# Kernel optimization log

Hardware: AMD Instinct MI355X
Metric: run time of the kernel (lower is better)

The kernel has to match this reference:

```python
import jax, jax.numpy as jnp
from jax import lax

D_MODEL = 1024
BATCH = 8
SEQ = 2048
DEPTH = 1
DEC_BATCH = 128
DEC_SEQ = 4
PAST_LEN = 16384

N_META = 16
D_MIX = D_MODEL
D_TM = D_MIX // 2
TM_HEAD = 64
TM_HEADS = D_TM // TM_HEAD
DECAY_RANK = 64
AAA_RANK = 64
GATE_RANK = 128
D_TM_PROJ = 3 * D_TM + DECAY_RANK + AAA_RANK + GATE_RANK
D_LRU = D_MIX - D_TM
LRU_BLOCKS = 8
LRU_BLOCK = D_LRU // LRU_BLOCKS
LRU_CONV_W = 4
LRU_C = 8.0
D_IN_PROJ = D_TM_PROJ + 2 * D_LRU
D_FF = 3 * D_MODEL
FFN_CONV_W = 3
EPS = 1e-6
GN_EPS = 64e-5


def _rms(x, g):
    xf = x.astype(jnp.float32)
    y = xf * lax.rsqrt(jnp.mean(xf * xf, -1, keepdims=True) + EPS)
    return (y * g.astype(jnp.float32)).astype(x.dtype)


def _causal_dwconv(x, buf, w, b):
    width = w.shape[0]
    seq = x.shape[1]
    xc = jnp.concatenate([buf.astype(x.dtype), x], axis=1)
    y = b + xc[:, 0:seq] * w[0]
    for j in range(1, width):
        y = y + xc[:, j:j + seq] * w[j]
    return y.astype(x.dtype), xc[:, seq:]


def _rwkv7(u, shift_buf, s0, mu, w0, w_up, a0, a_up, g_up, k_k, k_a, r_k, gn_g, gn_b):
    f32 = jnp.float32
    bsz, seq = u.shape[0], u.shape[1]
    prev = jnp.concatenate([shift_buf[:, None].astype(u.dtype), u[:, :-1]], axis=1)
    um = (u + (prev - u) * mu).astype(f32)
    cuts = [D_TM, 2 * D_TM, 3 * D_TM, 3 * D_TM + DECAY_RANK, 3 * D_TM + DECAY_RANK + AAA_RANK]
    r, k, v, xw, xa, xg = jnp.split(um, cuts, axis=-1)
    w_log = -jax.nn.softplus(-(w0 + jnp.tanh(xw) @ w_up)) - 0.5
    decay = jnp.exp(-jnp.exp(w_log))
    a = jax.nn.sigmoid(a0 + xa @ a_up)
    g = jax.nn.sigmoid(xg) @ g_up
    kk = k * k_k
    k = k * (1.0 + (a - 1.0) * k_a)
    heads = lambda t: t.astype(f32).reshape(bsz, seq, TM_HEADS, TM_HEAD)
    rh, kh, vh, dh, ah, kkh = map(heads, (r, k, v, decay, a, kk))
    kkh = kkh * lax.rsqrt(jnp.maximum(jnp.sum(kkh * kkh, -1, keepdims=True), 1e-24))

    def step(s, inp):
        r_t, d_t, k_t, v_t, kk_t, a_t = inp
        s_kk = jnp.einsum('bhvk,bhk->bhv', s, kk_t)
        s = (s * d_t[:, :, None, :]
             - s_kk[..., None] * (kk_t * a_t)[:, :, None, :]
             + v_t[..., None] * k_t[:, :, None, :])
        return s, jnp.einsum('bhvk,bhk->bhv', s, r_t)

    xs = tuple(jnp.moveaxis(t, 1, 0) for t in (rh, dh, kh, vh, kkh, ah))
    s_new, ys = lax.scan(step, s0.astype(f32), xs)
    y = jnp.moveaxis(ys, 0, 1)
    mean = jnp.mean(y, -1, keepdims=True)
    var = jnp.mean(jnp.square(y - mean), -1, keepdims=True)
    y = ((y - mean) * lax.rsqrt(var + GN_EPS)).reshape(bsz, seq, D_TM) * gn_g + gn_b
    bonus = (jnp.sum(rh * kh * r_k, -1, keepdims=True) * vh).reshape(bsz, seq, D_TM)
    out = (y + bonus) * g
    return out.astype(u.dtype), u[:, -1], s_new


def _rglru(xb, gate, conv_buf, h0, pos, conv_w, conv_b, wa, ba, wx, bx, lam, out_g):
    f32 = jnp.float32
    bsz, seq = xb.shape[0], xb.shape[1]
    xc, new_buf = _causal_dwconv(xb, conv_buf, conv_w, conv_b)
    xcf = xc.astype(f32)
    blocks = xcf.reshape(bsz, seq, LRU_BLOCKS, LRU_BLOCK)
    r_g = jax.nn.sigmoid(jnp.einsum('blhi,hij->blhj', blocks, wa).reshape(bsz, seq, D_LRU) + ba)
    i_g = jax.nn.sigmoid(jnp.einsum('blhi,hij->blhj', blocks, wx).reshape(bsz, seq, D_LRU) + bx)
    log_a = -LRU_C * r_g * jax.nn.softplus(-lam.astype(f32))
    a = jnp.exp(log_a)
    mult = jnp.where((pos == 0)[None, :, None], 1.0, jnp.sqrt(-jnp.expm1(2.0 * log_a)))
    b = xcf * i_g * mult
    b = b.at[:, 0].add(a[:, 0] * h0.astype(f32))

    def comb(l, r):
        return (l[0] * r[0], r[0] * l[1] + r[1])

    _, h = lax.associative_scan(comb, (a, b), axis=1)
    y = _rms(h * jax.nn.gelu(gate.astype(f32)), out_g)
    return y.astype(xb.dtype), new_buf, h[:, -1]


def _layer(x, pos, tm_shift, tm_wkv, lru_conv, lru_h, ffn_conv, w):
    (norm1_g, w_in, tm_mu, tm_w0, tm_w_up, tm_a0, tm_a_up, tm_g_up, tm_k_k, tm_k_a, tm_r_k,
     tm_gn_g, tm_gn_b, lru_conv_w, lru_conv_b, lru_wa, lru_ba, lru_wx, lru_bx, lru_lambda,
     lru_out_g, w_out, norm2_g, ffn_w_up, ffn_w_gate, ffn_conv_w, ffn_conv_b, ffn_w_down) = w
    xn = _rms(x, norm1_g)
    u = jnp.einsum('bld,de->ble', xn, w_in)
    u_tm, u_lx, u_lg = jnp.split(u, [D_TM_PROJ, D_TM_PROJ + D_LRU], axis=-1)
    y_tm, new_shift, new_wkv = _rwkv7(u_tm, tm_shift, tm_wkv, tm_mu, tm_w0, tm_w_up, tm_a0, tm_a_up,
                                      tm_g_up, tm_k_k, tm_k_a, tm_r_k, tm_gn_g, tm_gn_b)
    y_lru, new_lconv, new_h = _rglru(u_lx, u_lg, lru_conv, lru_h, pos, lru_conv_w, lru_conv_b,
                                     lru_wa, lru_ba, lru_wx, lru_bx, lru_lambda, lru_out_g)
    x = x + jnp.einsum('ble,ed->bld', jnp.concatenate([y_tm, y_lru], axis=-1), w_out)
    xn = _rms(x, norm2_g)
    up = jnp.einsum('bld,df->blf', xn, ffn_w_up)
    upc, new_fconv = _causal_dwconv(up, ffn_conv, ffn_conv_w, ffn_conv_b)
    hid = jax.nn.gelu(upc) * jnp.einsum('bld,df->blf', xn, ffn_w_gate)
    x = x + jnp.einsum('blf,fd->bld', hid, ffn_w_down)
    return x, (new_shift, new_wkv, new_lconv, new_h, new_fconv)


def setup_inputs(seed: int = 0) -> dict:
    key = jax.random.key(seed)
    ks = iter(jax.random.split(key, 48))
    nrm = lambda shape, scale: scale * jax.random.normal(next(ks), shape, jnp.float32)
    uni = lambda shape, lo, hi: jax.random.uniform(next(ks), shape, jnp.float32, lo, hi)
    a_init = uni((DEPTH, D_LRU), 0.9, 0.999) ** (1.0 / LRU_C)
    lam = jnp.log(a_init) - jnp.log1p(-a_init)
    return {
        'x_prompt': nrm((BATCH, SEQ, D_MODEL), 1.0),
        'x_sample': nrm((DEC_BATCH, DEC_SEQ, D_MODEL), 1.0),
        'state_tm_shift': nrm((DEPTH, DEC_BATCH, D_TM_PROJ), 1.0),
        'state_tm_wkv': nrm((DEPTH, DEC_BATCH, TM_HEADS, TM_HEAD, TM_HEAD), 0.1),
        'state_lru_conv': nrm((DEPTH, DEC_BATCH, LRU_CONV_W - 1, D_LRU), 1.0),
        'state_lru_h': nrm((DEPTH, DEC_BATCH, D_LRU), 0.5),
        'state_ffn_conv': nrm((DEPTH, DEC_BATCH, FFN_CONV_W - 1, D_FF), 1.0),
        'meta_tokens': nrm((N_META, D_MODEL), 1.0),
        'norm1_g': 1.0 + nrm((DEPTH, D_MODEL), 0.01),
        'w_in': nrm((DEPTH, D_MODEL, D_IN_PROJ), D_MODEL ** -0.5),
        'tm_mu': uni((DEPTH, D_TM_PROJ), 0.0, 1.0),
        'tm_w0': uni((DEPTH, D_TM), -6.0, 1.0),
        'tm_w_up': nrm((DEPTH, DECAY_RANK, D_TM), 0.1),
        'tm_a0': nrm((DEPTH, D_TM), 0.1),
        'tm_a_up': nrm((DEPTH, AAA_RANK, D_TM), 0.1),
        'tm_g_up': nrm((DEPTH, GATE_RANK, D_TM), GATE_RANK ** -0.5),
        'tm_k_k': 0.85 + nrm((DEPTH, D_TM), 0.02),
        'tm_k_a': 1.0 + nrm((DEPTH, D_TM), 0.02),
        'tm_r_k': nrm((DEPTH, TM_HEADS, TM_HEAD), 0.1),
        'tm_gn_g': 1.0 + nrm((DEPTH, D_TM), 0.01),
        'tm_gn_b': nrm((DEPTH, D_TM), 0.01),
        'lru_conv_w': nrm((DEPTH, LRU_CONV_W, D_LRU), LRU_CONV_W ** -0.5),
        'lru_conv_b': nrm((DEPTH, D_LRU), 0.01),
        'lru_wa': nrm((DEPTH, LRU_BLOCKS, LRU_BLOCK, LRU_BLOCK), LRU_BLOCK ** -0.5),
        'lru_ba': nrm((DEPTH, D_LRU), 0.1),
        'lru_wx': nrm((DEPTH, LRU_BLOCKS, LRU_BLOCK, LRU_BLOCK), LRU_BLOCK ** -0.5),
        'lru_bx': nrm((DEPTH, D_LRU), 0.1),
        'lru_lambda': lam,
        'lru_out_g': 1.0 + nrm((DEPTH, D_LRU), 0.01),
        'w_out': nrm((DEPTH, D_MIX, D_MODEL), D_MIX ** -0.5),
        'norm2_g': 1.0 + nrm((DEPTH, D_MODEL), 0.01),
        'ffn_w_up': nrm((DEPTH, D_MODEL, D_FF), D_MODEL ** -0.5),
        'ffn_w_gate': nrm((DEPTH, D_MODEL, D_FF), D_MODEL ** -0.5),
        'ffn_conv_w': nrm((DEPTH, FFN_CONV_W, D_FF), FFN_CONV_W ** -0.5),
        'ffn_conv_b': nrm((DEPTH, D_FF), 0.01),
        'ffn_w_down': nrm((DEPTH, D_FF, D_MODEL), D_FF ** -0.5),
        'norm_f_g': 1.0 + nrm((D_MODEL,), 0.01),
    }


def reference(x_prompt, x_sample, state_tm_shift, state_tm_wkv, state_lru_conv, state_lru_h,
              state_ffn_conv, meta_tokens, norm1_g, w_in, tm_mu, tm_w0, tm_w_up, tm_a0, tm_a_up,
              tm_g_up, tm_k_k, tm_k_a, tm_r_k, tm_gn_g, tm_gn_b, lru_conv_w, lru_conv_b, lru_wa,
              lru_ba, lru_wx, lru_bx, lru_lambda, lru_out_g, w_out, norm2_g, ffn_w_up, ffn_w_gate,
              ffn_conv_w, ffn_conv_b, ffn_w_down, norm_f_g):
    f32 = jnp.float32
    bsz = x_prompt.shape[0]
    xp = jnp.concatenate(
        [jnp.broadcast_to(meta_tokens[None].astype(x_prompt.dtype), (bsz, N_META, D_MODEL)), x_prompt],
        axis=1)
    xs = x_sample
    pos_p = jnp.arange(xp.shape[1])
    pos_s = PAST_LEN + jnp.arange(xs.shape[1])
    z_shift = jnp.zeros((bsz, D_TM_PROJ), xp.dtype)
    z_wkv = jnp.zeros((bsz, TM_HEADS, TM_HEAD, TM_HEAD), f32)
    z_lconv = jnp.zeros((bsz, LRU_CONV_W - 1, D_LRU), xp.dtype)
    z_h = jnp.zeros((bsz, D_LRU), f32)
    z_fconv = jnp.zeros((bsz, FFN_CONV_W - 1, D_FF), xp.dtype)
    p_states = [[] for _ in range(5)]
    s_states = [[] for _ in range(5)]
    for l in range(DEPTH):
        w = (norm1_g[l], w_in[l], tm_mu[l], tm_w0[l], tm_w_up[l], tm_a0[l], tm_a_up[l], tm_g_up[l],
             tm_k_k[l], tm_k_a[l], tm_r_k[l], tm_gn_g[l], tm_gn_b[l], lru_conv_w[l], lru_conv_b[l],
             lru_wa[l], lru_ba[l], lru_wx[l], lru_bx[l], lru_lambda[l], lru_out_g[l], w_out[l],
             norm2_g[l], ffn_w_up[l], ffn_w_gate[l], ffn_conv_w[l], ffn_conv_b[l], ffn_w_down[l])
        xp, ps = _layer(xp, pos_p, z_shift, z_wkv, z_lconv, z_h, z_fconv, w)
        xs, ss = _layer(xs, pos_s, state_tm_shift[l], state_tm_wkv[l], state_lru_conv[l],
                        state_lru_h[l], state_ffn_conv[l], w)
        for i in range(5):
            p_states[i].append(ps[i])
            s_states[i].append(ss[i])
    y_prompt = _rms(xp, norm_f_g)[:, N_META:]
    y_sample = _rms(xs, norm_f_g)
    p_tm_shift, p_tm_wkv, p_lru_conv, p_lru_h, p_ffn_conv = [jnp.stack(s) for s in p_states]
    s_tm_shift, s_tm_wkv, s_lru_conv, s_lru_h, s_ffn_conv = [jnp.stack(s) for s in s_states]
    return (y_prompt, y_sample, p_tm_shift, p_tm_wkv, p_lru_conv, p_lru_h, p_ffn_conv,
            s_tm_shift, s_tm_wkv, s_lru_conv, s_lru_h, s_ffn_conv)
```

## Files before the change

### kernel.hip

```cpp
#include <hip/hip_runtime.h>
#include <hip/hip_cooperative_groups.h>
#include <cstdio>
#include <cstdint>
#include <cmath>
namespace pg8 {
#define PG8_LAS __attribute__((address_space(3)))
typedef unsigned short bf16_t;
typedef short bf16x8 __attribute__((ext_vector_type(8)));
typedef float f32x4 __attribute__((ext_vector_type(4)));
typedef unsigned u32x4 __attribute__((ext_vector_type(4)));
constexpr int BM = 256, BK = 64, HALF = 128, HTB = HALF * BK * 2  , STAGE_BYTES = 8 * HTB, NXCD = 8, WGM = 8;

__host__ __device__ __forceinline__ int lds_byte(int r, int c) { const int st = (r >> 4) * 2 + (c >> 5), rr = r & 15, cc = c & 31, ob = rr * 64 + cc * 2; return st * 1024 + (ob ^ (((ob >> 9) & 1) << 5)); }
__host__ __device__ __forceinline__ void stage_rc(int b, int& R, int& C) { const int st = b / 1024, sb = b % 1024, swz = sb ^ (((sb >> 9) & 1) << 5); R = (st >> 1) * 16 + swz / 64; C = (st & 1) * 32 + (swz % 64) / 2; }
__host__ __device__ __forceinline__ int perm32(int rho) { const int n = rho >> 4, i = rho & 15; return 8 * (i >> 2) + 4 * n + (i & 3); }

struct Unit { int pm, pn; };
struct Gemm { const bf16_t* A; const bf16_t* Bt; int M, N, K; };

struct StaticOrder {
    int nM, nN, nwg, G, c;
    __host__ __device__ void init(int M, int N, int G_, int c_) { nM = M / BM; nN = N / BM; nwg = nM * nN; G = G_; c = c_; }
    __host__ __device__ bool next(int i, Unit& u) const {
        const long L = (long)i * G + c; if (L >= nwg) return false;
// ... 452 lines not shown
    for (int row = gw; row < MP; row += NGW) {
        const float* src = row < R_SAMPLE ? A.in[I_XP] + (size_t)row * D : row < R_META ? A.in[I_XS] + (size_t)(row - R_SAMPLE) * D : row < R_END ? A.in[I_META] + (size_t)(row - R_META) * D : nullptr;
        u32x2* o = (u32x2*)(XN + (size_t)row * D);
        if (!src) {
#pragma unroll
            for (int j = 0; j < 4; ++j) o[lane + 64 * j] = (u32x2){0u, 0u};
            continue; }
        f32x4 v[4]; float s = 0.f;
#pragma unroll
        for (int j = 0; j < 4; ++j) { v[j] = ((const f32x4*)src)[lane + 64 * j]; s += (v[j].x * v[j].x + v[j].y * v[j].y) + (v[j].z * v[j].z + v[j].w * v[j].w); }
        const float rs = rsqrtf(wave_sum(s) * (1.f / D) + EPS);
#pragma unroll
        for (int j = 0; j < 4; ++j) { const f32x4 g = ((const f32x4*)g1)[lane + 64 * j];
            o[lane + 64 * j] = (u32x2){pk2(v[j].x * rs * g.x, v[j].y * rs * g.y), pk2(v[j].z * rs * g.z, v[j].w * rs * g.w)}; }
    }
}

__device__ __forceinline__ void phase_e1(const Args& A, int G) {
    const int tid = threadIdx.x, lane = tid & 63, wave = tid >> 6;
    const int gw = blockIdx.x * 8 + wave, NGW = G * 8;
    unsigned char* ws = A.ws;
    const bf16* U = (const bf16*)(ws + WS_U); bf16* AP = (bf16*)(ws + WS_AP); bf16* XC = (bf16*)(ws + WS_XC);
    const float* mu = A.in[I_MU]; const float* sts = A.in[I_STS]; const float* slc = A.in[I_SLC]; const float* lcw = A.in[I_LCW]; const float* lcb = A.in[I_LCB];
    for (int row = gw; row < MP; row += NGW) {
        bf16* ap = AP + (size_t)row * 256; bf16* xc = XC + (size_t)row * 512;
        const RowInfo ri = row_info(row);
        if (ri.kind == 3) { ((u32x2*)ap)[lane] = (u32x2){0u, 0u}; ((u32x4*)xc)[lane] = (u32x4){0u, 0u, 0u, 0u}; continue; }
        const bf16* urow = U + (size_t)row * DIN;
        const int r1 = row_back(ri, row, 1);
        {
            const int c0 = 1536 + 4 * lane;
            const u32x2 uw = *(const u32x2*)(urow + c0);
            float u[4] = {lo16(uw.x), hi16(uw.x), lo16(uw.y), hi16(uw.y)}, p[4];
            if (r1 >= 0) { const u32x2 pw = *(const u32x2*)(U + (size_t)r1 * DIN + c0); p[0] = lo16(pw.x); p[1] = hi16(pw.x); p[2] = lo16(pw.y); p[3] = hi16(pw.y); }
            else if (ri.kind == 1) { const f32x4 pv = *(const f32x4*)(sts + (size_t)ri.b * DTMP + c0); p[0] = pv.x; p[1] = pv.y; p[2] = pv.z; p[3] = pv.w; }
            else { p[0] = p[1] = p[2] = p[3] = 0.f; }
            const f32x4 m4 = *(const f32x4*)(mu + c0);
            float o[4];
#pragma unroll
            for (int i = 0; i < 4; ++i) { const float um = u[i] + (p[i] - u[i]) * m4[i]; o[i] = lane < 16 ? tanh_(um) : lane < 32 ? um : sigm(um); }
            ((u32x2*)ap)[lane] = (u32x2){pk2(o[0], o[1]), pk2(o[2], o[3])};
        }
        {
            const int c = 8 * lane;
            float acc[8], cur[8];
            { const f32x4 b0 = *(const f32x4*)(lcb + c), b1 = *(const f32x4*)(lcb + c + 4); acc[0] = b0.x; acc[1] = b0.y; acc[2] = b0.z; acc[3] = b0.w; acc[4] = b1.x; acc[5] = b1.y; acc[6] = b1.z; acc[7] = b1.w; }
#pragma unroll
            for (int j = 0; j < 4; ++j) {
                float val[8];
                const int rj = (j == 3) ? row : row_back(ri, row, 3 - j);
                if (rj >= 0) unpack8(*(const u32x4*)(U + (size_t)rj * DIN + DTMP + c), val);
                else if (ri.kind == 1) { const float* s = slc + ((size_t)ri.b * 3 + (ri.t + j)) * 512 + c; const f32x4 a = *(const f32x4*)s, b = *(const f32x4*)(s + 4);
                    val[0] = a.x; val[1] = a.y; val[2] = a.z; val[3] = a.w; val[4] = b.x; val[5] = b.y; val[6] = b.z; val[7] = b.w; }
                else {
#pragma unroll
                    for (int i = 0; i < 8; ++i) val[i] = 0.f; }
                const f32x4 w0 = *(const f32x4*)(lcw + j * 512 + c), w1 = *(const f32x4*)(lcw + j * 512 + c + 4);
#pragma unroll
                for (int i = 0; i < 4; ++i) { acc[i] += w0[i] * val[i]; acc[4 + i] += w1[i] * val[4 + i]; }
                if (j == 3) {
#pragma unroll
                    for (int i = 0; i < 8; ++i) cur[i] = val[i]; }
            }
            u32x4 w; w.x = pk2(acc[0], acc[1]); w.y = pk2(acc[2], acc[3]); w.z = pk2(acc[4], acc[5]); w.w = pk2(acc[6], acc[7]);
            ((u32x4*)xc)[lane] = w;
            float* lco = nullptr;
            if (ri.kind == 0 && ri.t >= TP - 3) lco = A.out + O_PLC + ((size_t)ri.b * 3 + (ri.t - (TP - 3))) * 512 + c;
            else if (ri.kind == 1 && ri.t >= 1) lco = A.out + O_SLC + ((size_t)ri.b * 3 + (ri.t - 1)) * 512 + c;
            if (lco) { *(f32x4*)lco = (f32x4){cur[0], cur[1], cur[2], cur[3]}; *(f32x4*)(lco + 4) = (f32x4){cur[4], cur[5], cur[6], cur[7]}; }
        }
        float* sho = nullptr;
        if (ri.kind == 0 && ri.t == TP - 1) sho = A.out + O_PSHIFT + (size_t)ri.b * DTMP;
        else if (ri.kind == 1 && ri.t == DS - 1) sho = A.out + O_SSHIFT + (size_t)ri.b * DTMP;
        if (sho) for (int i = lane; i < DTMP; i += 64) sho[i] = bf2f(urow[i]);
    }
}

__device__ __forceinline__ float sum8(float x) { x += dpp_f<0xB1>(x); x += dpp_f<0x4E>(x); x += dpp_f<0x141>(x); return x; }
__device__ __forceinline__ void ld8f(const float* p, float (&f)[8]) { const f32x4 a = *(const f32x4*)p, b = *(const f32x4*)(p + 4); f[0] = a.x; f[1] = a.y; f[2] = a.z; f[3] = a.w; f[4] = b.x; f[5] = b.y; f[6] = b.z; f[7] = b.w; }
__device__ __forceinline__ u32x4 pack8(const float (&o)[8]) { u32x4 w; w.x = pk2(o[0], o[1]); w.y = pk2(o[2], o[3]); w.z = pk2(o[4], o[5]); w.w = pk2(o[6], o[7]); return w; }
__device__ __forceinline__ void phase_e2(const Args& A, int G) {
    const int tid = threadIdx.x, lane = tid & 63, wave = tid >> 6;
    unsigned char* ws = A.ws;
    const bf16* U = (const bf16*)(ws + WS_U); const bf16* GB = (const bf16*)(ws + WS_GB); const bf16* GA = (const bf16*)((unsigned char*)A.out + DO_GA);
    bf16* REC = (bf16*)(ws + WS_REC); bf16* LRU = (bf16*)(ws + WS_LRU);
    float* LTOT = (float*)((unsigned char*)A.out + DO_LTOT); float* BON = (float*)((unsigned char*)A.out + DO_BON);
    const float* mu = A.in[I_MU]; const float* sts = A.in[I_STS]; const float* slc = A.in[I_SLC]; const float* slh = A.in[I_SLH];
    for (int unit = blockIdx.x; unit < 513 + DB; unit += G) {
        int row0, ntok, kind;
        if (unit < 512) { row0 = unit * 32; ntok = 32; kind = 0; } else if (unit == 512) { row0 = R_META; ntok = 16; kind = 2; } else { row0 = R_SAMPLE + (unit - 513) * 4; ntok = 4; kind = 1; }
        const int c = tid;
        const float sp = softplus_(-A.in[I_LAM][c]);
        const float cw0 = A.in[I_LCW][c], cw1 = A.in[I_LCW][512 + c], cw2 = A.in[I_LCW][1024 + c], cw3 = A.in[I_LCW][1536 + c], cbias = A.in[I_LCB][c];
        const float ba_ = A.in[I_LBA][c], bx_ = A.in[I_LBX][c];
        float l1 = 0.f, l2 = 0.f, l3 = 0.f, H = 0.f, P = 1.f;
        if (kind == 0) { const RowInfo ri0 = row_info(row0);
            l1 = bf2f(U[(size_t)row_back(ri0, row0, 1) * DIN + DTMP + c]); l2 = bf2f(U[(size_t)row_back(ri0, row0, 2) * DIN + DTMP + c]); l3 = bf2f(U[(size_t)row_back(ri0, row0, 3) * DIN + DTMP + c]); }
        else if (kind == 1) { const int b = unit - 513; l3 = slc[((size_t)b * 3 + 0) * 512 + c]; l2 = slc[((size_t)b * 3 + 1) * 512 + c]; l1 = slc[((size_t)b * 3 + 2) * 512 + c]; H = slh[(size_t)b * 512 + c]; }
#pragma unroll 4
        for (int j = 0; j < ntok; ++j) {
            const int row = row0 + j;
            const float l0 = bf2f(U[(size_t)row * DIN + DTMP + c]);
            const float xc = cbias + cw0 * l3 + cw1 * l2 + cw2 * l1 + cw3 * l0;
            l3 = l2; l2 = l1; l1 = l0;
            const float ra = bf2f(GB[(size_t)row * 1024 + c]) + ba_, ix = bf2f(GB[(size_t)row * 1024 + 512 + c]) + bx_;
            const float rg = sigm(ra), ig = sigm(ix);
            const float la = -8.f * rg * sp, a = __expf(la);
            float mult = sqrtf(fmaxf(1.f - __expf(2.f * la), 0.f)); if (kind == 2 && j == 0) mult = 1.f;
            H = a * H + xc * ig * mult; P = P * a;
            LRU[(size_t)row * 1024 + c] = (bf16)f2bf(H); LRU[(size_t)row * 1024 + 512 + c] = (bf16)f2bf(kind == 1 ? 0.f : P);
        }
        if (kind == 1) A.out[O_SLH + (size_t)(unit - 513) * 512 + c] = H;
        else { LTOT[((size_t)unit * 2 + 0) * 512 + c] = P; LTOT[((size_t)unit * 2 + 1) * 512 + c] = H; }
    }
    {
        const int c = 8 * lane, h = lane >> 3, gw = blockIdx.x * 8 + wave, NGW = G * 8;
        float mr[8], mk[8], w0[8], a0[8], kkw[8], kaw[8], rkw[8];
        ld8f(mu + c, mr); ld8f(mu + 512 + c, mk); ld8f(A.in[I_W0] + c, w0); ld8f(A.in[I_A0] + c, a0); ld8f(A.in[I_KK] + c, kkw); ld8f(A.in[I_KA] + c, kaw); ld8f(A.in[I_RK] + c, rkw);
        for (int row = gw; row < R_END; row += NGW) {
            const RowInfo ri = row_info(row); const int r1 = row_back(ri, row, 1);
            const bf16* ur = U + (size_t)row * DIN;
            float u_r[8], u_k[8], p_r[8], p_k[8], wp[8], ap[8];
            unpack8(*(const u32x4*)(ur + c), u_r); unpack8(*(const u32x4*)(ur + 512 + c), u_k);
            unpack8(*(const u32x4*)(GA + (size_t)row * 1536 + c), wp); unpack8(*(const u32x4*)(GA + (size_t)row * 1536 + 512 + c), ap);
            if (r1 >= 0) { unpack8(*(const u32x4*)(U + (size_t)r1 * DIN + c), p_r); unpack8(*(const u32x4*)(U + (size_t)r1 * DIN + 512 + c), p_k); }
            else if (ri.kind == 1) { ld8f(sts + (size_t)ri.b * DTMP + c, p_r); ld8f(sts + (size_t)ri.b * DTMP + 512 + c, p_k); }
            else {
#pragma unroll
                for (int i = 0; i < 8; ++i) { p_r[i] = 0.f; p_k[i] = 0.f; } }
            float av[8], xv[8], kk[8], kp[8], ss = 0.f, bs = 0.f;
#pragma unroll
            for (int i = 0; i < 8; ++i) {
                const float um_r = u_r[i] + (p_r[i] - u_r[i]) * mr[i], um_k = u_k[i] + (p_k[i] - u_k[i]) * mk[i];
                const float z = -(wp[i] + w0[i]);
                const float w_log = -(fmaxf(z, 0.f) + __logf(1.f + __expf(-fabsf(z)))) - 0.5f;
                const float e = __expf(w_log); xv[i] = 1.f - __expf(-e);
                av[i] = sigm(ap[i] + a0[i]);
                kk[i] = um_k * kkw[i]; ss += kk[i] * kk[i];
                kp[i] = um_k * (1.f + (av[i] - 1.f) * kaw[i]);
                bs += um_r * kp[i] * rkw[i];
            }
            ss = sum8(ss); bs = sum8(bs);
            const float rn = rsqrtf(fmaxf(ss, 1e-24f));
#pragma unroll
            for (int i = 0; i < 8; ++i) kk[i] *= rn;
            bf16* rec = REC + ((size_t)row * 8 + h) * 256 + (lane & 7) * 8;
            *(u32x4*)rec = pack8(av); *(u32x4*)(rec + 64) = pack8(xv); *(u32x4*)(rec + 128) = pack8(kk); *(u32x4*)(rec + 192) = pack8(kp);
            if ((lane & 7) == 0) BON[(size_t)row * 8 + h] = bs;
        }
    }
}

struct Raw { bf16 a, x, kk, kp, ur, uv, pr, pv; };
__device__ __forceinline__ void m2_load(Raw (&raw)[4], const bf16* REC, const bf16* U, int b, int h, int t0, int ns, int k, int sub) {
#pragma unroll
    for (int i = 0; i < 4; ++i) {
        const int s = sub + 8 * i;
        raw[i].a = 0; raw[i].x = 0; raw[i].kk = 0; raw[i].kp = 0; raw[i].ur = 0; raw[i].uv = 0; raw[i].pr = 0; raw[i].pv = 0;
        if (s < ns) {
            const int t = t0 + s, row = prompt_row(b, t);
            const bf16* rec = REC + ((size_t)row * 8 + h) * 256;
            raw[i].a = rec[k]; raw[i].x = rec[64 + k]; raw[i].kk = rec[128 + k]; raw[i].kp = rec[192 + k];
            const bf16* ur = U + (size_t)row * DIN + h * 64 + k; raw[i].ur = ur[0]; raw[i].uv = ur[1024];
            if (t > 0) { const bf16* pr = U + (size_t)prompt_row(b, t - 1) * DIN + h * 64 + k; raw[i].pr = pr[0]; raw[i].pv = pr[1024]; }
        }
    }
}
__device__ __forceinline__ void m2_store(const Raw (&raw)[4], LAS float* buf, float mu_r, float mu_v, int k, int sub, int ns) {
#pragma unroll
    for (int i = 0; i < 4; ++i) {
        const int s = sub + 8 * i;
        if (s < ns) {
            LAS float* p = buf + s * 384;
            const float a = bf2f(raw[i].a), kk = bf2f(raw[i].kk), ur = bf2f(raw[i].ur), uv = bf2f(raw[i].uv);
            p[k] = kk; p[64 + k] = bf2f(raw[i].x); p[128 + k] = kk * a; p[192 + k] = bf2f(raw[i].kp);
            p[256 + k] = ur + (bf2f(raw[i].pr) - ur) * mu_r; p[320 + k] = uv + (bf2f(raw[i].pv) - uv) * mu_v;
        }
    }
}
struct StepOps { f32x4 kk, x, ka, kp, r; float v; };
__device__ __forceinline__ void ops_load(StepOps& o, const LAS float* p, int ks, int vrow) {
    o.kk = *(const LAS f32x4*)(p + 4 * ks); o.x = *(const LAS f32x4*)(p + 64 + 4 * ks); o.ka = *(const LAS f32x4*)(p + 128 + 4 * ks);
    o.kp = *(const LAS f32x4*)(p + 192 + 4 * ks); o.r = *(const LAS f32x4*)(p + 256 + 4 * ks); o.v = p[320 + vrow];
}
__device__ __forceinline__ float scan_step(f32x4& S, const StepOps& o) {
    float d = (S.x * o.kk.x + S.y * o.kk.y) + (S.z * o.kk.z + S.w * o.kk.w); d = allsum16(d);
    S = S - S * o.x - d * o.ka + o.v * o.kp;
    float y = (S.x * o.r.x + S.y * o.r.y) + (S.z * o.r.z + S.w * o.r.w); return allsum16(y);
}
__device__ __forceinline__ void phase_m2(const Args& A, LAS unsigned char* lds, int G) {
    const int tid = threadIdx.x, lane = tid & 63, wave = tid >> 6;
    unsigned char* ws = A.ws;
    const bf16* U = (const bf16*)(ws + WS_U); const bf16* REC = (const bf16*)(ws + WS_REC); float* Y = (float*)(ws + WS_Y);
    const float* LTOT = (const float*)((unsigned char*)A.out + DO_LTOT); float* CARRY = (float*)((unsigned char*)A.out + DO_CARRY);
    const float* mu = A.in[I_MU];
    for (int b = blockIdx.x; b < NB; b += G) {
        const int c = tid; float carry = LTOT[((size_t)512 * 2 + 1) * 512 + c];
        float Pv[64], Hv[64];
#pragma unroll
        for (int i = 0; i < 64; ++i) { const int un = b * 64 + i; Pv[i] = LTOT[((size_t)un * 2 + 0) * 512 + c]; Hv[i] = LTOT[((size_t)un * 2 + 1) * 512 + c]; }
#pragma unroll
        for (int i = 0; i < 64; ++i) { CARRY[((size_t)b * 64 + i) * 512 + c] = carry; carry = Pv[i] * carry + Hv[i]; }
        A.out[O_PLH + (size_t)b * 512 + c] = carry;
    }
    const int ks = lane & 15, rl = lane >> 4;
    for (int item = blockIdx.x; item < 256; item += G) {
        const int bh = item >> 2, q = item & 3, b = bh >> 3, h = bh & 7;
        const int k = tid & 63, sub = tid >> 6;
        const float mu_r = mu[h * 64 + k], mu_v = mu[1024 + h * 64 + k];
        const int wv = wave & 3, vrow = 16 * q + 4 * wv + rl;
        f32x4 S = (f32x4){0.f, 0.f, 0.f, 0.f};
        Raw raw[4];
        LAS float* buf0 = (LAS float*)lds; LAS float* buf1 = (LAS float*)(lds + 49152); LAS float* ybuf = (LAS float*)(lds + 98304) + wv * 128;
        __syncthreads();
        m2_load(raw, REC, U, b, h, 0, 16, k, sub);
        m2_store(raw, buf0, mu_r, mu_v, k, sub, 16);
        __syncthreads();
        for (int blk = 0; blk < 65; ++blk) {
            const int t0 = blk == 0 ? 0 : 16 + 32 * (blk - 1), ns = blk == 0 ? 16 : 32;
            if (blk + 1 < 65) m2_load(raw, REC, U, b, h, 16 + 32 * blk, 32, k, sub);
            if (wave < 4) {
                const LAS float* buf = (blk & 1) ? buf1 : buf0;
                StepOps oa, ob; ops_load(oa, buf, ks, vrow);
                for (int s = 0; s < ns; s += 2) {
                    ops_load(ob, buf + (s + 1) * 384, ks, vrow);
                    const float y0 = scan_step(S, oa);
                    if (ks == 0) ybuf[s * 4 + rl] = y0;
                    if (s + 2 < ns) ops_load(oa, buf + (s + 2) * 384, ks, vrow);
                    const float y1 = scan_step(S, ob);
                    if (ks == 0) ybuf[(s + 1) * 4 + rl] = y1;
                }
                if (ks < ns) Y[(size_t)prompt_row(b, t0 + ks) * 512 + h * 64 + vrow] = ybuf[ks * 4 + rl];
                if (ks + 16 < ns) Y[(size_t)prompt_row(b, t0 + ks + 16) * 512 + h * 64 + vrow] = ybuf[(ks + 16) * 4 + rl];
            }
            if (blk + 1 < 65) m2_store(raw, (blk & 1) ? buf0 : buf1, mu_r, mu_v, k, sub, 32);
            __syncthreads();
        }
        if (wave < 4) *(f32x4*)(A.out + O_PWKV + ((size_t)(b * 8 + h) * 64 + vrow) * 64 + 4 * ks) = S;
    }
    const float* swkv = A.in[I_SWKV]; const float* sts = A.in[I_STS];
#pragma unroll 2
    for (int task = blockIdx.x * 8 + wave; task < DB * NH * 16; task += G * 8) {
        const int bh = task >> 4, rg = task & 15, b = bh >> 3, h = bh & 7, v = 4 * rg + rl;
        f32x4 S = *(const f32x4*)(swkv + ((size_t)bh * 64 + v) * 64 + 4 * ks);
        const f32x4 mr4 = *(const f32x4*)(mu + h * 64 + 4 * ks); const float mv = mu[1024 + h * 64 + v];
        StepOps o[DS];
#pragma unroll
        for (int t = 0; t < DS; ++t) {
            const int row = R_SAMPLE + 4 * b + t;
            const bf16* rec = REC + ((size_t)row * 8 + h) * 256 + 4 * ks;
            const u32x2 wa = *(const u32x2*)rec, wx = *(const u32x2*)(rec + 64), wk = *(const u32x2*)(rec + 128), wp = *(const u32x2*)(rec + 192);
            const f32x4 a4 = (f32x4){lo16(wa.x), hi16(wa.x), lo16(wa.y), hi16(wa.y)};
            o[t].x = (f32x4){lo16(wx.x), hi16(wx.x), lo16(wx.y), hi16(wx.y)};
            o[t].kk = (f32x4){lo16(wk.x), hi16(wk.x), lo16(wk.y), hi16(wk.y)}; o[t].kp = (f32x4){lo16(wp.x), hi16(wp.x), lo16(wp.y), hi16(wp.y)};
            const u32x2 wr_ = *(const u32x2*)(U + (size_t)row * DIN + h * 64 + 4 * ks);
            const f32x4 ur4 = (f32x4){lo16(wr_.x), hi16(wr_.x), lo16(wr_.y), hi16(wr_.y)};
            const float uv = bf2f(U[(size_t)row * DIN + 1024 + h * 64 + v]);
            f32x4 pr4; float pv;
            if (t > 0) { const u32x2 w = *(const u32x2*)(U + (size_t)(row - 1) * DIN + h * 64 + 4 * ks); pr4 = (f32x4){lo16(w.x), hi16(w.x), lo16(w.y), hi16(w.y)}; pv = bf2f(U[(size_t)(row - 1) * DIN + 1024 + h * 64 + v]); }
            else { pr4 = *(const f32x4*)(sts + (size_t)b * DTMP + h * 64 + 4 * ks); pv = sts[(size_t)b * DTMP + 1024 + h * 64 + v]; }
            o[t].r = ur4 + (pr4 - ur4) * mr4; o[t].v = uv + (pv - uv) * mv; o[t].ka = o[t].kk * a4;
        }
#pragma unroll
        for (int t = 0; t < DS; ++t) { const float y = scan_step(S, o[t]); if (ks == 0) Y[(size_t)(R_SAMPLE + 4 * b + t) * 512 + h * 64 + v] = y; }
        *(f32x4*)(A.out + O_SWKV + ((size_t)bh * 64 + v) * 64 + 4 * ks) = S;
    }
}

__device__ __forceinline__ void phase_m3(const Args& A, int G) {
    const int tid = threadIdx.x, lane = tid & 63, wave = tid >> 6;
    const int gw = blockIdx.x * 8 + wave, NGW = G * 8;
    unsigned char* ws = A.ws;
    const bf16* U = (const bf16*)(ws + WS_U); const bf16* GA = (const bf16*)((unsigned char*)A.out + DO_GA); const bf16* LRU = (const bf16*)(ws + WS_LRU);
    const float* Y = (const float*)(ws + WS_Y); const float* CARRY = (const float*)((unsigned char*)A.out + DO_CARRY); const float* BON = (const float*)((unsigned char*)A.out + DO_BON);
    bf16* MIX = (bf16*)(ws + WS_MIX);
    const float* sts = A.in[I_STS];
    const int c = 8 * lane, h = lane >> 3;
    float mv[8], gg[8], gb[8], og[8];
    ld8f(A.in[I_MU] + 1024 + c, mv); ld8f(A.in[I_GNG] + c, gg); ld8f(A.in[I_GNB] + c, gb); ld8f(A.in[I_LOG] + c, og);
    for (int row = gw; row < MP; row += NGW) {
        bf16* mo = MIX + (size_t)row * D;
        const RowInfo ri = row_info(row);
        if (ri.kind == 3) { ((u32x4*)mo)[lane] = (u32x4){0u, 0u, 0u, 0u}; ((u32x4*)mo)[64 + lane] = (u32x4){0u, 0u, 0u, 0u}; continue; }
        const int r1 = row_back(ri, row, 1);
        float y[8], uv[8], pv[8], g[8], hv[8], pp[8], gt[8], cr[8];
        ld8f(Y + (size_t)row * 512 + c, y);
        unpack8(*(const u32x4*)(U + (size_t)row * DIN + 1024 + c), uv);
        unpack8(*(const u32x4*)(GA + (size_t)row * 1536 + 1024 + c), g);
        unpack8(*(const u32x4*)(LRU + (size_t)row * 1024 + c), hv); unpack8(*(const u32x4*)(LRU + (size_t)row * 1024 + 512 + c), pp);
        unpack8(*(const u32x4*)(U + (size_t)row * DIN + DTMP + 512 + c), gt);
        const float bon = BON[(size_t)row * 8 + h];
        if (r1 >= 0) unpack8(*(const u32x4*)(U + (size_t)r1 * DIN + 1024 + c), pv);
        else if (ri.kind == 1) ld8f(sts + (size_t)ri.b * DTMP + 1024 + c, pv);
        else {
#pragma unroll
            for (int i = 0; i < 8; ++i) pv[i] = 0.f; }
        if (ri.kind == 0) ld8f(CARRY + ((size_t)ri.b * 64 + ((row & 2047) >> 5)) * 512 + c, cr);
        else {
#pragma unroll
            for (int i = 0; i < 8; ++i) cr[i] = 0.f; }
        float s = 0.f;
#pragma unroll
        for (int i = 0; i < 8; ++i) s += y[i];
        const float mean = sum8(s) * (1.f / 64.f);
        float q = 0.f;
#pragma unroll
        for (int i = 0; i < 8; ++i) { y[i] -= mean; q += y[i] * y[i]; }
        const float rstd = rsqrtf(sum8(q) * (1.f / 64.f) + GN_EPS);
        float o[8];
#pragma unroll
        for (int i = 0; i < 8; ++i) { const float vv = uv[i] + (pv[i] - uv[i]) * mv[i]; o[i] = (y[i] * rstd * gg[i] + gb[i] + bon * vv) * g[i]; }
        *(u32x4*)(mo + c) = pack8(o);
        float z[8], s2 = 0.f;
#pragma unroll
        for (int i = 0; i < 8; ++i) { z[i] = (hv[i] + pp[i] * cr[i]) * gelu_tanh(gt[i]); s2 += z[i] * z[i]; }
        const float rs = rsqrtf(wave_sum(s2) * (1.f / 512.f) + EPS);
#pragma unroll
        for (int i = 0; i < 8; ++i) o[i] = z[i] * rs * og[i];
        *(u32x4*)(mo + 512 + c) = pack8(o);
    }
}

__device__ __forceinline__ void phase_final(const Args& A, int G) {
    const int tid = threadIdx.x, lane = tid & 63, wave = tid >> 6;
    const int gw = blockIdx.x * 8 + wave, NGW = G * 8;
    const float* ssq = (const float*)(A.ws + WS_SSQ2); const float* gf = A.in[I_NFG];
    for (int row = gw; row < M_MAIN; row += NGW) {
        const float rs = row_rs(ssq, row);
        f32x4* p = (f32x4*)(A.out + (size_t)row * D);
#pragma unroll
        for (int j = 0; j < 4; ++j) { const f32x4 g = ((const f32x4*)gf)[lane + 64 * j]; f32x4 v = p[lane + 64 * j]; v = v * rs * g; p[lane + 64 * j] = v; }
    }
}

namespace cg = cooperative_groups;
__global__ void __launch_bounds__(512, 2) mk_fwd(Args args) {
    extern __shared__ __attribute__((aligned(16))) unsigned char lds_raw[];
    LAS unsigned char* lds = (LAS unsigned char*)lds_raw;
    const int G = gridDim.x, tid = threadIdx.x;
    volatile LAS unsigned* MISC = (volatile LAS unsigned*)(lds + 131072 + 320);
    if (tid < 64) ((LAS unsigned*)(lds + 131072))[tid + 64] = 0u, ((LAS unsigned*)(lds + 131072))[tid] = 0u;
    __syncthreads();
    const int lo = args.ph_lo, hi = args.ph_hi;
    XcdBarrier bar; bar.bar = (unsigned*)(args.ws + WS_CTL) + 4096; bar.x = 0; bar.st = nullptr;
    if (hi - lo > 1) bar = xcd_barrier_post((unsigned*)(args.ws + WS_CTL) + 4096, MISC + 8);
    if (lo < 0) cg::this_grid().sync();
#define IN(k) (lo <= (k) && (k) < hi)
#define SEAM(k) do { if (IN(k) && IN((k) + 1)) xcd_barrier(bar); } while (0)
    unsigned char* ws = args.ws; unsigned char* ob = (unsigned char*)args.out;
    if (IN(0)) { phase_p0(args, lds, G); } SEAM(0);
    if (IN(1)) { pg8::Gemm g{(const bf16*)(ws + WS_XN), (const bf16*)(ws + WS_WIN), MP, DIN, D}; pg8::StaticOrder S; S.init(MP, DIN, G, (int)blockIdx.x);
        EpiPlain E{(bf16*)(ws + WS_U), DIN}; pg8::gemm_phase<EpiPlain, pg8::StaticOrder, true, true>(lds, g, S, E); } SEAM(1);
    if (IN(2)) { phase_e1(args, G); } SEAM(2);
    if (IN(3)) {
        { pg8::Gemm g{(const bf16*)(ws + WS_AP), (const bf16*)(ws + WS_BA), MP, 1536, 256}; pg8::StaticOrder S; S.init(MP, 1536, G, (int)blockIdx.x);
          EpiPlain E{(bf16*)(ob + DO_GA), 1536}; pg8::gemm_phase<EpiPlain, pg8::StaticOrder, true, true>(lds, g, S, E); }
        { pg8::Gemm g{(const bf16*)(ws + WS_XC), (const bf16*)(ws + WS_BB), MP, 1024, 512}; pg8::StaticOrder S; S.init(MP, 1024, G, (int)blockIdx.x);
          EpiPlain E{(bf16*)(ws + WS_GB), 1024}; pg8::gemm_phase<EpiPlain, pg8::StaticOrder, true, true>(lds, g, S, E); }
    } SEAM(3);
    if (IN(4)) { phase_e2(args, G); } SEAM(4);
    if (IN(5)) { phase_m2(args, lds, G); } SEAM(5);
    if (IN(6)) { phase_m3(args, G); } SEAM(6);
    if (IN(7)) { pg8::Gemm g{(const bf16*)(ws + WS_MIX), (const bf16*)(ob + DO_WOUT), MP, D, D}; pg8::StaticOrder S; S.init(MP, D, G, (int)blockIdx.x);
        EpiX1 E{args.in[I_XP], args.in[I_XS], args.in[I_META], args.out, (bf16*)(ws + WS_X1B), (float*)(ws + WS_SSQ1)};
        pg8::gemm_phase<EpiX1, pg8::StaticOrder, true, true>(lds, g, S, E); } SEAM(7);
    if (IN(8)) { pg8::Gemm g{(const bf16*)(ws + WS_X1B), (const bf16*)(ws + WS_WUP), MP, DFF, D}; pg8::StaticOrder S; S.init(MP, DFF, G, (int)blockIdx.x);
        EpiUp E{(const float*)(ws + WS_SSQ1), (bf16*)(ws + WS_UP), args.out + O_PFC, args.out + O_SFC};
        pg8::gemm_phase<EpiUp, pg8::StaticOrder, true, true>(lds, g, S, E); } SEAM(8);
    if (IN(9)) { pg8::Gemm g{(const bf16*)(ws + WS_X1B), (const bf16*)(ws + WS_WGATE), M_MAIN, DFF, D}; pg8::StaticOrder S; S.init(M_MAIN, DFF, G, (int)blockIdx.x);
        EpiGate E{(const float*)(ws + WS_SSQ1), (const bf16*)(ws + WS_UP), args.in[I_SFC], args.in[I_FCW], args.in[I_FCB], (bf16*)(ws + WS_HID)};
        pg8::gemm_phase<EpiGate, pg8::StaticOrder, true, true>(lds, g, S, E); } SEAM(9);
    if (IN(10)) { pg8::Gemm g{(const bf16*)(ws + WS_HID), (const bf16*)(ws + WS_WDOWN), M_MAIN, D, DFF}; pg8::StaticOrder S; S.init(M_MAIN, D, G, (int)blockIdx.x);
        EpiDown E{args.out, (float*)(ws + WS_SSQ2)};
        pg8::gemm_phase<EpiDown, pg8::StaticOrder, true, true>(lds, g, S, E); } SEAM(10);
    if (IN(11)) { phase_final(args, G); }
#undef IN
#undef SEAM
}

extern "C" void kernel_launch(void* const* d_in, const int* in_sizes, int n_in, void* d_out, int out_size, void* d_ws, size_t ws_size, hipStream_t stream) {
    static int grid = 0;
    if (grid == 0) {
        if (n_in != N_IN || (size_t)out_size != O_END || ws_size < 256 * MiB) { fprintf(stderr, "kernel_launch: unexpected shapes n_in %d out %d ws %zu\n", n_in, out_size, ws_size); grid = -1; return; }
        int dev = 0, cus = 0, per_cu = 0;
        (void)hipGetDevice(&dev); (void)hipDeviceGetAttribute(&cus, hipDeviceAttributeMultiprocessorCount, dev);
        if (hipFuncSetAttribute((const void*)mk_fwd, hipFuncAttributeMaxDynamicSharedMemorySize, LDS_BYTES) != hipSuccess) { fprintf(stderr, "kernel_launch: hipFuncSetAttribute failed\n"); grid = -1; return; }
        if (hipOccupancyMaxActiveBlocksPerMultiprocessor(&per_cu, (const void*)mk_fwd, 512, LDS_BYTES) != hipSuccess || per_cu < 1) per_cu = 1;
        (void)hipGetLastError();
        grid = cus > 0 ? cus : 256;
    }
    if (grid < 0) return;
    Args a{};
    for (int i = 0; i < N_IN; ++i) a.in[i] = (const float*)d_in[i];
    a.out = (float*)d_out; a.ws = (unsigned char*)d_ws;
#if MK_ONE_LAUNCH
    (void)hipMemsetAsync((char*)d_ws + WS_CTL, 0, CTL_ZERO_BYTES, stream);
    a.ph_lo = 0; a.ph_hi = NPH;
    void* kargs[] = {&a};
    hipError_t e = hipLaunchCooperativeKernel((const void*)mk_fwd, dim3(grid), dim3(512), kargs, LDS_BYTES, stream);
    if (e != hipSuccess) fprintf(stderr, "cooperative launch failed: %s (grid %d)\n", hipGetErrorString(e), grid);
#else
    for (int ph = 0; ph < NPH; ++ph) for (int rep = 0; rep < 1 + ((MK_REP_MASK >> ph) & 1); ++rep) { a.ph_lo = ph; a.ph_hi = ph + 1; hipLaunchKernelGGL(mk_fwd, dim3(grid), dim3(512), LDS_BYTES, stream, a); }
#endif
}
```

Before: 1.423 ms.

## Warp-specialize RWKV prompt scan with producer waves and fused lagged reductions

The prompt RWKV-7 scan now splits roles: waves 4-7 act only as producers, loading and staging the next chunk into LDS two blocks ahead, while waves 0-3 only run the recurrence. The per-step output reduction is deferred by one step and interleaved with the next step's decay-dot reduction via DPP, which shortens the serial dependency chain. The staged operands are precomputed as (1-x) and -(kk*a) so the state update is a pure FMA chain. The risks are more registers from doubling the Raw buffer and subtle off-by-one indexing in ybuf, which was widened to hold the lagged outputs.

Measured after the change: 1.352 ms. -5.0%, faster.

```diff
diff --git a/kernel.hip b/kernel.hip
--- a/kernel.hip
+++ b/kernel.hip
@@ -628,10 +628,10 @@
 }
 
 struct Raw { bf16 a, x, kk, kp, ur, uv, pr, pv; };
-__device__ __forceinline__ void m2_load(Raw (&raw)[4], const bf16* REC, const bf16* U, int b, int h, int t0, int ns, int k, int sub) {
-#pragma unroll
-    for (int i = 0; i < 4; ++i) {
-        const int s = sub + 8 * i;
+__device__ __forceinline__ void m2_load(Raw (&raw)[8], const bf16* REC, const bf16* U, int b, int h, int t0, int ns, int k, int sub) {
+#pragma unroll
+    for (int i = 0; i < 8; ++i) {
+        const int s = sub + 4 * i;
         raw[i].a = 0; raw[i].x = 0; raw[i].kk = 0; raw[i].kp = 0; raw[i].ur = 0; raw[i].uv = 0; raw[i].pr = 0; raw[i].pv = 0;
         if (s < ns) {
             const int t = t0 + s, row = prompt_row(b, t);
@@ -642,27 +642,35 @@
         }
     }
 }
-__device__ __forceinline__ void m2_store(const Raw (&raw)[4], LAS float* buf, float mu_r, float mu_v, int k, int sub, int ns) {
-#pragma unroll
-    for (int i = 0; i < 4; ++i) {
-        const int s = sub + 8 * i;
+__device__ __forceinline__ void m2_store(const Raw (&raw)[8], LAS float* buf, float mu_r, float mu_v, int k, int sub, int ns) {
+#pragma unroll
+    for (int i = 0; i < 8; ++i) {
+        const int s = sub + 4 * i;
         if (s < ns) {
             LAS float* p = buf + s * 384;
             const float a = bf2f(raw[i].a), kk = bf2f(raw[i].kk), ur = bf2f(raw[i].ur), uv = bf2f(raw[i].uv);
-            p[k] = kk; p[64 + k] = bf2f(raw[i].x); p[128 + k] = kk * a; p[192 + k] = bf2f(raw[i].kp);
+            p[k] = kk; p[64 + k] = 1.f - bf2f(raw[i].x); p[128 + k] = -(kk * a); p[192 + k] = bf2f(raw[i].kp);
             p[256 + k] = ur + (bf2f(raw[i].pr) - ur) * mu_r; p[320 + k] = uv + (bf2f(raw[i].pv) - uv) * mu_v;
         }
     }
 }
-struct StepOps { f32x4 kk, x, ka, kp, r; float v; };
+typedef float f32x2 __attribute__((ext_vector_type(2)));
+struct StepOps { f32x4 kk, dd, nka, kp, r; float v; };
 __device__ __forceinline__ void ops_load(StepOps& o, const LAS float* p, int ks, int vrow) {
-    o.kk = *(const LAS f32x4*)(p + 4 * ks); o.x = *(const LAS f32x4*)(p + 64 + 4 * ks); o.ka = *(const LAS f32x4*)(p + 128 + 4 * ks);
+    o.kk = *(const LAS f32x4*)(p + 4 * ks); o.dd = *(const LAS f32x4*)(p + 64 + 4 * ks); o.nka = *(const LAS f32x4*)(p + 128 + 4 * ks);
     o.kp = *(const LAS f32x4*)(p + 192 + 4 * ks); o.r = *(const LAS f32x4*)(p + 256 + 4 * ks); o.v = p[320 + vrow];
 }
+__device__ __forceinline__ float dot4(const f32x4 a, const f32x4 b) { f32x2 t = a.xy * b.xy; t = a.zw * b.zw + t; return t.x + t.y; }
+__device__ __forceinline__ void scan_step2(f32x4& S, const StepOps& o, float& yp) {
+    float d = dot4(S, o.kk);
+    d += dpp_f<0xB1>(d); yp += dpp_f<0xB1>(yp); d += dpp_f<0x4E>(d); yp += dpp_f<0x4E>(yp);
+    d += dpp_f<0x141>(d); yp += dpp_f<0x141>(yp); d += dpp_f<0x140>(d); yp += dpp_f<0x140>(yp);
+    S = S * o.dd + d * o.nka + o.v * o.kp;
+}
 __device__ __forceinline__ float scan_step(f32x4& S, const StepOps& o) {
-    float d = (S.x * o.kk.x + S.y * o.kk.y) + (S.z * o.kk.z + S.w * o.kk.w); d = allsum16(d);
-    S = S - S * o.x - d * o.ka + o.v * o.kp;
-    float y = (S.x * o.r.x + S.y * o.r.y) + (S.z * o.r.z + S.w * o.r.w); return allsum16(y);
+    float d = dot4(S, o.kk); d = allsum16(d);
+    S = S * o.dd + d * o.nka + o.v * o.kp;
+    float y = dot4(S, o.r); return allsum16(y);
 }
 __device__ __forceinline__ void phase_m2(const Args& A, LAS unsigned char* lds, int G) {
     const int tid = threadIdx.x, lane = tid & 63, wave = tid >> 6;
@@ -682,34 +690,34 @@
     const int ks = lane & 15, rl = lane >> 4;
     for (int item = blockIdx.x; item < 256; item += G) {
         const int bh = item >> 2, q = item & 3, b = bh >> 3, h = bh & 7;
-        const int k = tid & 63, sub = tid >> 6;
+        const int k = tid & 63, sub = (tid >> 6) & 3;
         const float mu_r = mu[h * 64 + k], mu_v = mu[1024 + h * 64 + k];
         const int wv = wave & 3, vrow = 16 * q + 4 * wv + rl;
         f32x4 S = (f32x4){0.f, 0.f, 0.f, 0.f};
-        Raw raw[4];
-        LAS float* buf0 = (LAS float*)lds; LAS float* buf1 = (LAS float*)(lds + 49152); LAS float* ybuf = (LAS float*)(lds + 98304) + wv * 128;
+        Raw raw[8];
+        LAS float* buf0 = (LAS float*)lds; LAS float* buf1 = (LAS float*)(lds + 49152); LAS float* ybuf = (LAS float*)(lds + 98304) + wv * 132;
         __syncthreads();
-        m2_load(raw, REC, U, b, h, 0, 16, k, sub);
-        m2_store(raw, buf0, mu_r, mu_v, k, sub, 16);
+        if (wave >= 4) { m2_load(raw, REC, U, b, h, 0, 16, k, sub); m2_store(raw, buf0, mu_r, mu_v, k, sub, 16); m2_load(raw, REC, U, b, h, 16, 32, k, sub); }
         __syncthreads();
         for (int blk = 0; blk < 65; ++blk) {
             const int t0 = blk == 0 ? 0 : 16 + 32 * (blk - 1), ns = blk == 0 ? 16 : 32;
-            if (blk + 1 < 65) m2_load(raw, REC, U, b, h, 16 + 32 * blk, 32, k, sub);
-            if (wave < 4) {
+            if (wave >= 4) {
+                if (blk + 1 < 65) m2_store(raw, (blk & 1) ? buf0 : buf1, mu_r, mu_v, k, sub, 32);
+                if (blk + 2 < 65) m2_load(raw, REC, U, b, h, 16 + 32 * (blk + 1), 32, k, sub);
+            } else {
                 const LAS float* buf = (blk & 1) ? buf1 : buf0;
                 StepOps oa, ob; ops_load(oa, buf, ks, vrow);
+                float yp = 0.f;
                 for (int s = 0; s < ns; s += 2) {
                     ops_load(ob, buf + (s + 1) * 384, ks, vrow);
-                    const float y0 = scan_step(S, oa);
-                    if (ks == 0) ybuf[s * 4 + rl] = y0;
+                    scan_step2(S, oa, yp); ybuf[s * 4 + rl] = yp; yp = dot4(S, oa.r);
                     if (s + 2 < ns) ops_load(oa, buf + (s + 2) * 384, ks, vrow);
-                    const float y1 = scan_step(S, ob);
-                    if (ks == 0) ybuf[(s + 1) * 4 + rl] = y1;
+                    scan_step2(S, ob, yp); ybuf[(s + 1) * 4 + rl] = yp; yp = dot4(S, ob.r);
                 }
-                if (ks < ns) Y[(size_t)prompt_row(b, t0 + ks) * 512 + h * 64 + vrow] = ybuf[ks * 4 + rl];
-                if (ks + 16 < ns) Y[(size_t)prompt_row(b, t0 + ks + 16) * 512 + h * 64 + vrow] = ybuf[(ks + 16) * 4 + rl];
+                yp = allsum16(yp); ybuf[ns * 4 + rl] = yp;
+                if (ks < ns) Y[(size_t)prompt_row(b, t0 + ks) * 512 + h * 64 + vrow] = ybuf[(ks + 1) * 4 + rl];
+                if (ks + 16 < ns) Y[(size_t)prompt_row(b, t0 + ks + 16) * 512 + h * 64 + vrow] = ybuf[(ks + 17) * 4 + rl];
             }
-            if (blk + 1 < 65) m2_store(raw, (blk & 1) ? buf0 : buf1, mu_r, mu_v, k, sub, 32);
             __syncthreads();
         }
         if (wave < 4) *(f32x4*)(A.out + O_PWKV + ((size_t)(b * 8 + h) * 64 + vrow) * 64 + 4 * ks) = S;
@@ -727,7 +735,7 @@
             const bf16* rec = REC + ((size_t)row * 8 + h) * 256 + 4 * ks;
             const u32x2 wa = *(const u32x2*)rec, wx = *(const u32x2*)(rec + 64), wk = *(const u32x2*)(rec + 128), wp = *(const u32x2*)(rec + 192);
             const f32x4 a4 = (f32x4){lo16(wa.x), hi16(wa.x), lo16(wa.y), hi16(wa.y)};
-            o[t].x = (f32x4){lo16(wx.x), hi16(wx.x), lo16(wx.y), hi16(wx.y)};
+            o[t].dd = 1.f - (f32x4){lo16(wx.x), hi16(wx.x), lo16(wx.y), hi16(wx.y)};
             o[t].kk = (f32x4){lo16(wk.x), hi16(wk.x), lo16(wk.y), hi16(wk.y)}; o[t].kp = (f32x4){lo16(wp.x), hi16(wp.x), lo16(wp.y), hi16(wp.y)};
             const u32x2 wr_ = *(const u32x2*)(U + (size_t)row * DIN + h * 64 + 4 * ks);
             const f32x4 ur4 = (f32x4){lo16(wr_.x), hi16(wr_.x), lo16(wr_.y), hi16(wr_.y)};
@@ -735,7 +743,7 @@
             f32x4 pr4; float pv;
             if (t > 0) { const u32x2 w = *(const u32x2*)(U + (size_t)(row - 1) * DIN + h * 64 + 4 * ks); pr4 = (f32x4){lo16(w.x), hi16(w.x), lo16(w.y), hi16(w.y)}; pv = bf2f(U[(size_t)(row - 1) * DIN + 1024 + h * 64 + v]); }
             else { pr4 = *(const f32x4*)(sts + (size_t)b * DTMP + h * 64 + 4 * ks); pv = sts[(size_t)b * DTMP + 1024 + h * 64 + v]; }
-            o[t].r = ur4 + (pr4 - ur4) * mr4; o[t].v = uv + (pv - uv) * mv; o[t].ka = o[t].kk * a4;
+            o[t].r = ur4 + (pr4 - ur4) * mr4; o[t].v = uv + (pv - uv) * mv; o[t].nka = -(o[t].kk * a4);
         }
 #pragma unroll
         for (int t = 0; t < DS; ++t) { const float y = scan_step(S, o[t]); if (ks == 0) Y[(size_t)(R_SAMPLE + 4 * b + t) * 512 + h * 64 + v] = y; }
```
